# Performance work log

Measured on AMD Instinct MI355X. Metric: run time of the kernel, lower is better.

The kernel has to match this reference:

```python
"""Hybrid decoder trunk: DEPTH layers, each with parallel head groups (S5 diagonal SSM + causal multi-scale pooling).

Per layer (pre-RMSNorm on every sub-layer, plain residual adds):
  h = x + 0.5 * SwiGLU_1(norm(x))                                  # macaron half-step FFN (before mixing)
  z = norm(h) @ W_in                                               # one combined input projection (D -> D)
  z_ssm = z[..., :512]  -> S5 (32 groups x 16 ch, 64-dim complex state each), Re(C s) + D u, GLU
  z_pool = z[..., 512:] -> 4 groups x 128 ch, trailing means over 2/4/8/16 positions minus token,
                           per-group linear map, per-channel scale
  h = h + concat(ssm_out, pool_out) @ W_out                        # one output projection
  h = h + 0.5 * SwiGLU_2(norm(h))                                  # macaron half-step FFN (after mixing)
  h = h + sigmoid(norm(h) @ W_gate) * (p[i] @ W_ple)               # gated per-layer input embedding
Output: final RMSNorm.

Inputs: x (BATCH, SEQ, D_MODEL) f32, p (DEPTH, BATCH, SEQ, 256) f32, per-layer weights stacked on a
leading DEPTH axis. Output: (BATCH, SEQ, D_MODEL).
"""
import math
import jax, jax.numpy as jnp
from jax import lax

D_MODEL = 1024
BATCH = 16
SEQ = 4096
DEPTH = 4

PLE_DIM = 256
D_FF = 2816
MIX_WIDTH = D_MODEL
SSM_WIDTH = MIX_WIDTH // 2
POOL_WIDTH = MIX_WIDTH - SSM_WIDTH
SSM_GROUP_CH = 16
SSM_GROUPS = SSM_WIDTH // SSM_GROUP_CH
SSM_STATE = 64
POOL_WINDOWS = (2, 4, 8, 16)
POOL_GROUP_CH = POOL_WIDTH // len(POOL_WINDOWS)
EPS = 1e-6
DT_MIN = 1e-3
DT_MAX = 1e-1


def rms_norm(x, g):
    x32 = x.astype(jnp.float32)
    y = x32 * lax.rsqrt(jnp.mean(x32 * x32, axis=-1, keepdims=True) + EPS)
    return (y * g.astype(jnp.float32)).astype(x.dtype)


def swiglu(x, wi, wo):
    gu = x @ wi
    g, u = jnp.split(gu, 2, axis=-1)
    return (jax.nn.silu(g) * u) @ wo


def _ssm_combine(e1, e2):
    a1, b1 = e1
    a2, b2 = e2
    return a1 * a2, a2 * b1 + b2


def s5_mixer(u, lam_re, lam_im, log_dt, b_re, b_im, c_re, c_im, d_skip, w_glu):
    """u: (B, L, SSM_WIDTH). Groups of 16 channels drive one 64-dim complex diagonal state (MIMO)."""
    bsz, seq, _ = u.shape
    f32 = jnp.float32
    u32 = u.astype(f32)
    ug = u32.reshape(bsz, seq, SSM_GROUPS, SSM_GROUP_CH)
    lam = lax.complex(lam_re.astype(f32), lam_im.astype(f32))
    dt = jnp.exp(log_dt.astype(f32))[:, None]
    lam_bar = jnp.exp(lam * dt)
    b = lax.complex(b_re.astype(f32), b_im.astype(f32))
    b_bar = ((lam_bar - 1.0) / lam)[..., None] * b
    bu = jnp.einsum('blgh,gph->blgp', ug.astype(jnp.complex64), b_bar)
    a = jnp.broadcast_to(lam_bar[None, None], (1, seq, SSM_GROUPS, SSM_STATE))
    _, states = lax.associative_scan(_ssm_combine, (a, bu), axis=1)
    c = lax.complex(c_re.astype(f32), c_im.astype(f32))
    y = jnp.real(jnp.einsum('blgp,ghp->blgh', states, c)).reshape(bsz, seq, SSM_WIDTH)
    y = y + d_skip.astype(f32) * u32
    y = jax.nn.gelu(y)
    y = y * jax.nn.sigmoid(y @ w_glu.astype(f32))
    return y.astype(u.dtype)


def pool_mixer(u, w_pool, scale):
    """u: (B, L, POOL_WIDTH). Causal trailing mean per group (window 2/4/8/16) minus token."""
    bsz, seq, _ = u.shape
    u32 = u.astype(jnp.float32)
    cs = lax.cumsum(u32, axis=1)
    count = jnp.arange(1, seq + 1, dtype=jnp.float32)[:, None]
    outs = []
    for gi, win in enumerate(POOL_WINDOWS):
        sl = slice(gi * POOL_GROUP_CH, (gi + 1) * POOL_GROUP_CH)
        cg = cs[..., sl]
        prev = jnp.pad(cg, ((0, 0), (win, 0), (0, 0)))[:, :seq]
        mean = (cg - prev) / jnp.minimum(count, float(win))
        outs.append((mean - u32[..., sl]) @ w_pool[gi].astype(jnp.float32))
    y = jnp.concatenate(outs, axis=-1) * scale.astype(jnp.float32)
    return y.astype(u.dtype)


def setup_inputs(seed: int = 0) -> dict:
    key = jax.random.key(seed)
    ks = jax.random.split(key, 32)
    f32 = jnp.float32
    nrm = lambda k, shape, s: jax.random.normal(k, shape, f32) * s
    n_idx = jnp.arange(SSM_STATE, dtype=f32)
    lam_re = -0.5 + nrm(ks[0], (DEPTH, SSM_GROUPS, SSM_STATE), 0.01)
    lam_im = math.pi * n_idx[None, None, :] + nrm(ks[1], (DEPTH, SSM_GROUPS, SSM_STATE), 0.01)
    log_dt = jax.random.uniform(ks[2], (DEPTH, SSM_GROUPS), f32, math.log(DT_MIN), math.log(DT_MAX))
    return {
        "x": nrm(ks[3], (BATCH, SEQ, D_MODEL), 1.0),
        "p": nrm(ks[4], (DEPTH, BATCH, SEQ, PLE_DIM), 1.0),
        "ffn1_norm": 1.0 + nrm(ks[5], (DEPTH, D_MODEL), 0.02),
        "ffn1_wi": nrm(ks[6], (DEPTH, D_MODEL, 2 * D_FF), D_MODEL ** -0.5),
        "ffn1_wo": nrm(ks[7], (DEPTH, D_FF, D_MODEL), D_FF ** -0.5),
        "mix_norm": 1.0 + nrm(ks[8], (DEPTH, D_MODEL), 0.02),
        "w_in": nrm(ks[9], (DEPTH, D_MODEL, MIX_WIDTH), D_MODEL ** -0.5),
        "ssm_lambda_re": lam_re,
        "ssm_lambda_im": lam_im,
        "ssm_log_dt": log_dt,
        "ssm_b_re": nrm(ks[10], (DEPTH, SSM_GROUPS, SSM_STATE, SSM_GROUP_CH), (2.0 * SSM_GROUP_CH) ** -0.5),
        "ssm_b_im": nrm(ks[11], (DEPTH, SSM_GROUPS, SSM_STATE, SSM_GROUP_CH), (2.0 * SSM_GROUP_CH) ** -0.5),
        "ssm_c_re": nrm(ks[12], (DEPTH, SSM_GROUPS, SSM_GROUP_CH, SSM_STATE), (2.0 * SSM_STATE) ** -0.5),
        "ssm_c_im": nrm(ks[13], (DEPTH, SSM_GROUPS, SSM_GROUP_CH, SSM_STATE), (2.0 * SSM_STATE) ** -0.5),
        "ssm_d": nrm(ks[14], (DEPTH, SSM_WIDTH), 1.0),
        "ssm_w_glu": nrm(ks[15], (DEPTH, SSM_WIDTH, SSM_WIDTH), SSM_WIDTH ** -0.5),
        "pool_w": nrm(ks[16], (DEPTH, len(POOL_WINDOWS), POOL_GROUP_CH, POOL_GROUP_CH), POOL_GROUP_CH ** -0.5),
        "pool_scale": 1.0 + nrm(ks[17], (DEPTH, POOL_WIDTH), 0.02),
        "w_out": nrm(ks[18], (DEPTH, MIX_WIDTH, D_MODEL), MIX_WIDTH ** -0.5),
        "ffn2_norm": 1.0 + nrm(ks[19], (DEPTH, D_MODEL), 0.02),
        "ffn2_wi": nrm(ks[20], (DEPTH, D_MODEL, 2 * D_FF), D_MODEL ** -0.5),
        "ffn2_wo": nrm(ks[21], (DEPTH, D_FF, D_MODEL), D_FF ** -0.5),
        "ple_norm": 1.0 + nrm(ks[22], (DEPTH, D_MODEL), 0.02),
        "ple_w_gate": nrm(ks[23], (DEPTH, D_MODEL, D_MODEL), D_MODEL ** -0.5),
        "ple_w_proj": nrm(ks[24], (DEPTH, PLE_DIM, D_MODEL), PLE_DIM ** -0.5),
        "final_norm": 1.0 + nrm(ks[25], (D_MODEL,), 0.02),
    }


def reference(x, p, ffn1_norm, ffn1_wi, ffn1_wo, mix_norm, w_in,
              ssm_lambda_re, ssm_lambda_im, ssm_log_dt, ssm_b_re, ssm_b_im, ssm_c_re, ssm_c_im,
              ssm_d, ssm_w_glu, pool_w, pool_scale, w_out,
              ffn2_norm, ffn2_wi, ffn2_wo, ple_norm, ple_w_gate, ple_w_proj, final_norm):
    h = x
    for i in range(DEPTH):
        h = h + 0.5 * swiglu(rms_norm(h, ffn1_norm[i]), ffn1_wi[i], ffn1_wo[i])
        z = rms_norm(h, mix_norm[i]) @ w_in[i]
        y_ssm = s5_mixer(z[..., :SSM_WIDTH], ssm_lambda_re[i], ssm_lambda_im[i], ssm_log_dt[i],
                         ssm_b_re[i], ssm_b_im[i], ssm_c_re[i], ssm_c_im[i], ssm_d[i], ssm_w_glu[i])
        y_pool = pool_mixer(z[..., SSM_WIDTH:], pool_w[i], pool_scale[i])
        h = h + jnp.concatenate([y_ssm, y_pool], axis=-1) @ w_out[i]
        h = h + 0.5 * swiglu(rms_norm(h, ffn2_norm[i]), ffn2_wi[i], ffn2_wo[i])
        gate = jax.nn.sigmoid((rms_norm(h, ple_norm[i]) @ ple_w_gate[i]).astype(jnp.float32))
        h = h + (gate * (p[i] @ ple_w_proj[i]).astype(jnp.float32)).astype(h.dtype)
    return rms_norm(h, final_norm)
```

## Files before the change

### kernel.hip

```cpp
#include <hip/hip_runtime.h>
#include <hip/hip_cooperative_groups.h>
#include <cstdio>
namespace cg = cooperative_groups;

#define LAS __attribute__((address_space(3)))
typedef unsigned short bf16_t;
typedef short bf16x8 __attribute__((ext_vector_type(8)));
typedef float f32x4 __attribute__((ext_vector_type(4)));
typedef float f32x2 __attribute__((ext_vector_type(2)));
typedef unsigned u32x4 __attribute__((ext_vector_type(4)));
typedef unsigned u32x2 __attribute__((ext_vector_type(2)));

constexpr int TT = 65536;
constexpr int SEQ = 4096;
constexpr int DM = 1024;
constexpr int FF = 2816;
constexpr int NLAYER = 4;
constexpr int NTHREADS = 512;
constexpr int STAGE_LDS = 131072;
constexpr int RS_LDS = 24576;
constexpr int LDS_BYTES = STAGE_LDS + RS_LDS;

constexpr size_t WS_HB0 = 0;
constexpr size_t WS_HB1 = 134217728ull;
// ... 142 lines not shown
#pragma unroll
            for (int m = 0; m < 4; ++m)
#pragma unroll
                for (int n = 0; n < 2; ++n) acc[a][b][m][n] = (f32x4){0.f, 0.f, 0.f, 0.f};
    bf16x8 At[4][2], B0[2][2], B1[2][2];
    const char* cA = (const char*)g.A + (size_t)cur.pm * tstep; const char* cB = (const char*)g.Bt + (size_t)cur.pn * tstep;
    PG8_STAGE(PG8_SB(0, 0), cB, voffB); PG8_STAGE(PG8_SA(0, 0), cA, voffA); PG8_STAGE(PG8_SB(0, 1), cB + hstep, voffB); PG8_STAGE(PG8_SA(0, 1), cA + hstep, voffA);
    if (wr == 1) PG8_BAR;
    PG8_WAIT_V(4); PG8_BAR;
    PG8_STAGE(PG8_SB(1, 0), cB + kstep, voffB); PG8_STAGE(PG8_SA(1, 0), cA + kstep, voffA); PG8_STAGE(PG8_SB(1, 1), cB + hstep + kstep, voffB);
    PG8_WAIT_V(6); PG8_BAR;
    for (;;) {
        const bool has_next = S.next(ui + 1, nxt);
        const char* nA = has_next ? (const char*)g.A + (size_t)nxt.pm * tstep : cA; const char* nB = has_next ? (const char*)g.Bt + (size_t)nxt.pn * tstep : cB;
#pragma nounroll
        for (int t = 0; t < nt; t += 2) {
            const bool last = (t == nt - 2);
            const char* a1 = cA + (size_t)(t + 1) * kstep;
            const char* a2 = last ? nA : cA + (size_t)(t + 2) * kstep; const char* b2 = last ? nB : cB + (size_t)(t + 2) * kstep;
            const char* a3 = a2 + kstep; const char* b3 = b2 + kstep;
            PG8_LDB(B0, 0, 0); PG8_SCHED; PG8_LDA(At, 0, 0); PG8_STAGE(PG8_SA(1, 1), a1 + hstep, voffA);
            PG8_WAIT_L(8); PG8_BAR; PG8_WAIT_L(0); PG8_MMA(0, 0, At, B0); PG8_BAR; PG8_SCHED;
            PG8_LDB(B1, 0, 1); PG8_STAGE(PG8_SB(0, 0), b2, voffB);
            PG8_BAR; PG8_WAIT_L(0); PG8_MMA(0, 1, At, B1); PG8_BAR;
            PG8_LDA(At, 0, 1); PG8_STAGE(PG8_SA(0, 0), a2, voffA);
            PG8_BAR; PG8_WAIT_L(0); PG8_MMA(1, 0, At, B0); PG8_BAR; PG8_SCHED;
            PG8_STAGE(PG8_SB(0, 1), b2 + hstep, voffB);
            PG8_WAIT_V(6); PG8_BAR; PG8_MMA(1, 1, At, B1); PG8_BAR;
            PG8_LDB(B0, 1, 0); PG8_SCHED; PG8_LDA(At, 1, 0); PG8_STAGE(PG8_SA(0, 1), a2 + hstep, voffA);
            PG8_WAIT_L(8); PG8_BAR; PG8_WAIT_L(0); PG8_MMA(0, 0, At, B0); PG8_BAR; PG8_SCHED;
            PG8_LDB(B1, 1, 1); PG8_STAGE(PG8_SB(1, 0), b3, voffB);
            PG8_BAR; PG8_WAIT_L(0); PG8_MMA(0, 1, At, B1); PG8_BAR;
            PG8_LDA(At, 1, 1); PG8_STAGE(PG8_SA(1, 0), a3, voffA);
            PG8_BAR; PG8_WAIT_L(0); PG8_MMA(1, 0, At, B0); PG8_BAR; PG8_SCHED;
            PG8_STAGE(PG8_SB(1, 1), b3 + hstep, voffB);
            PG8_WAIT_V(6); PG8_BAR; PG8_MMA(1, 1, At, B1); PG8_BAR;
        }
        E(acc, cur, ui, wr, wc, fr, fq);
        if (!has_next) break;
#pragma unroll
        for (int a = 0; a < 2; ++a)
#pragma unroll
            for (int b = 0; b < 2; ++b)
#pragma unroll
                for (int m = 0; m < 4; ++m)
#pragma unroll
                    for (int n = 0; n < 2; ++n) acc[a][b][m][n] = (f32x4){0.f, 0.f, 0.f, 0.f};
        cur = nxt; cA = nA; cB = nB; ++ui;
    }
    PG8_WAIT_V(0);
    if (wr == 0) PG8_BAR;
    PG8_BAR;
#undef PG8_SA
#undef PG8_SB
#undef PG8_STAGE
#undef PG8_LDA
#undef PG8_LDB
#undef PG8_MMA
#undef PG8_WAIT_V
#undef PG8_WAIT_L
#undef PG8_BAR
#undef PG8_SCHED
}
}
using pg8::Unit;
typedef f32x4 AccT[2][2][4][2];

__device__ __forceinline__ size_t tn_slot(int pm, int pn, int wave, int ai, int m, int bj) { return ((size_t)((pm * 4 + pn) * 8 + wave) * 16 + (ai * 4 + m) * 2 + bj); }
__device__ __forceinline__ size_t tn_index(int row, int col) {
    const int pm = row >> 8, rl = row & 255, pn = col >> 8, cl = col & 255;
    const int ai = rl >> 7, wr = (rl >> 6) & 1, m = (rl >> 4) & 3, fr = rl & 15, bj = cl >> 7, wc = (cl >> 5) & 3, fq = (cl >> 3) & 3, e = cl & 7;
    return (tn_slot(pm, pn, wr * 4 + wc, ai, m, bj) * 64 + fq * 16 + fr) * 8 + e;
}
struct EpiSwiGLU {
    bf16_t* O; const LAS float* rs;
    __device__ __forceinline__ void operator()(const AccT& acc, const Unit& u, int ui, int wr, int wc, int fr, int fq) const {
        const int col = u.pn * 128 + wc * 32 + 8 * fq;
#pragma unroll
        for (int ai = 0; ai < 2; ++ai)
#pragma unroll
            for (int m = 0; m < 4; ++m) {
                const int rl = ai * 128 + wr * 64 + m * 16 + fr; const float r = rs[((u.pm >> 3) & 3) * 256 + rl];
                const float nr = -1.4426950408889634f * r, r2 = r * r;
                unsigned w[4];
#pragma unroll
                for (int n = 0; n < 2; ++n)
#pragma unroll
                    for (int hlf = 0; hlf < 2; ++hlf) {
                        const f32x2 a = {acc[ai][0][m][n][2 * hlf], acc[ai][0][m][n][2 * hlf + 1]}, b = {acc[ai][1][m][n][2 * hlf], acc[ai][1][m][n][2 * hlf + 1]};
                        const f32x2 t = a * nr;
                        f32x2 d; d.x = __builtin_amdgcn_exp2f(t.x); d.y = __builtin_amdgcn_exp2f(t.y); d = d + 1.0f;
                        f32x2 q; q.x = __builtin_amdgcn_rcpf(d.x); q.y = __builtin_amdgcn_rcpf(d.y);
                        const f32x2 o = ((a * b) * r2) * q;
                        w[n * 2 + hlf] = cvt_pk_bf16(o.x, o.y);
                    }
                u32x4 wv; wv.x = w[0]; wv.y = w[1]; wv.z = w[2]; wv.w = w[3];
                *GP(u32x4, O + (size_t)(u.pm * 256 + rl) * FF + col) = wv;
            }
    }
};
template <int MODE> struct EpiH {
    const bf16_t* hin; bf16_t* hout; unsigned char* lo; float* ssp; float alpha; const bf16_t* proj; const LAS float* rs;
    template <int NM> __device__ __forceinline__ void round(const AccT& acc, const Unit& u, int ai, int m0, int wr, int wc, int fr, int fq) const {
        u32x4 hv[NM][2], pv[NM][2]; u32x2 lv[NM][2];
#pragma unroll
        for (int mm = 0; mm < NM; ++mm) {
            const int rl = ai * 128 + wr * 64 + (m0 + mm) * 16 + fr;
            const size_t off = (size_t)(u.pm * 256 + rl) * DM + u.pn * 256 + wc * 32 + 8 * fq;
#pragma unroll
            for (int bj = 0; bj < 2; ++bj) {
                const size_t tn = (tn_slot(u.pm, u.pn, wr * 4 + wc, ai, m0 + mm, bj) * 64 + fq * 16 + fr) * 8;
                hv[mm][bj] = *GP(const u32x4, hin + off + bj * 128); lv[mm][bj] = *GP(const u32x2, lo + tn);
                if (MODE == 1) pv[mm][bj] = *GP(const u32x4, proj + tn);
            }
        }
#pragma unroll
        for (int mm = 0; mm < NM; ++mm) {
            const int m = m0 + mm;
            const int rl = ai * 128 + wr * 64 + m * 16 + fr; const int row = u.pm * 256 + rl;
            const size_t off = (size_t)row * DM + u.pn * 256 + wc * 32 + 8 * fq;
            float r = 1.f; if (MODE == 1) r = rs[((u.pm >> 3) & 3) * 256 + rl];
            f32x2 ss2 = {0.f, 0.f};
#pragma unroll
            for (int bj = 0; bj < 2; ++bj) {
                const u32x4 H = hv[mm][bj]; const u32x2 L = lv[mm][bj];
                unsigned wh[4], wl[2] = {0u, 0u};
#pragma unroll
                for (int p = 0; p < 4; ++p) {
                    const unsigned hw = (p == 0) ? H.x : (p == 1) ? H.y : (p == 2) ? H.z : H.w;
                    const f32x2 a2 = {acc[ai][bj][m][p >> 1][2 * (p & 1)], acc[ai][bj][m][p >> 1][2 * (p & 1) + 1]};
                    f32x2 d;
                    if (MODE == 0) d = a2 * alpha;
                    else { const unsigned pw = (p == 0) ? pv[mm][bj].x : (p == 1) ? pv[mm][bj].y : (p == 2) ? pv[mm][bj].z : pv[mm][bj].w;
                        const f32x2 t = a2 * (-1.4426950408889634f * r);
                        f32x2 e; e.x = __builtin_amdgcn_exp2f(t.x); e.y = __builtin_amdgcn_exp2f(t.y); e = e + 1.0f;
                        f32x2 q; q.x = __builtin_amdgcn_rcpf(e.x); q.y = __builtin_amdgcn_rcpf(e.y);
                        d = q * (f32x2){bflo(pw), bfhi(pw)}; }
                    const f32x2 h2 = {bflo(hw), bfhi(hw)};
                    const int lw = (int)((p < 2) ? L.x : L.y);
                    const f32x2 l2 = (p & 1) ? __builtin_amdgcn_cvt_pk_f32_fp8(lw, true) : __builtin_amdgcn_cvt_pk_f32_fp8(lw, false);
                    const f32x2 o = __builtin_elementwise_fma(l2, (f32x2){1.0f / 512.0f, 1.0f / 512.0f}, h2 + d);
                    const unsigned w = cvt_pk_bf16(o.x, o.y); wh[p] = w;
                    const f32x2 rem = (o - (f32x2){bflo(w), bfhi(w)}) * 512.0f;
                    wl[p >> 1] = (p & 1) ? (unsigned)__builtin_amdgcn_cvt_pk_fp8_f32(rem.x, rem.y, (int)wl[p >> 1], true) : (unsigned)__builtin_amdgcn_cvt_pk_fp8_f32(rem.x, rem.y, (int)wl[p >> 1], false);
                    ss2 = __builtin_elementwise_fma(o, o, ss2);
                }
                *GP(u32x4, hout + off + bj * 128) = (u32x4){wh[0], wh[1], wh[2], wh[3]}; *GP(u32x2, lo + (tn_slot(u.pm, u.pn, wr * 4 + wc, ai, m, bj) * 64 + fq * 16 + fr) * 8) = (u32x2){wl[0], wl[1]};
            }
            float ss = ss2.x + ss2.y;
            ss += __shfl_xor(ss, 16); ss += __shfl_xor(ss, 32);
            if (fq == 0) *GP(float, ssp + (size_t)(u.pn * 4 + wc) * TT + row) = ss;
        }
        asm volatile("" ::: "memory");
    }
    __device__ __forceinline__ void operator()(const AccT& acc, const Unit& u, int ui, int wr, int wc, int fr, int fq) const {
        if (MODE == 0) { round<4>(acc, u, 0, 0, wr, wc, fr, fq); round<4>(acc, u, 1, 0, wr, wc, fr, fq); }
        else { round<2>(acc, u, 0, 0, wr, wc, fr, fq); round<2>(acc, u, 0, 2, wr, wc, fr, fq); round<2>(acc, u, 1, 0, wr, wc, fr, fq); round<2>(acc, u, 1, 2, wr, wc, fr, fq); }
    }
};
struct EpiZ {
    bf16_t* Z; const LAS float* rs;
    __device__ __forceinline__ void operator()(const AccT& acc, const Unit& u, int ui, int wr, int wc, int fr, int fq) const {
#pragma unroll
        for (int ai = 0; ai < 2; ++ai)
#pragma unroll
            for (int m = 0; m < 4; ++m) {
                const int rl = ai * 128 + wr * 64 + m * 16 + fr; const float r = rs[((u.pm >> 3) & 3) * 256 + rl];
                bf16_t* p = Z + (size_t)(u.pm * 256 + rl) * DM + u.pn * 256 + wc * 32 + 8 * fq;
#pragma unroll
                for (int bj = 0; bj < 2; ++bj) { const f32x4 a0 = acc[ai][bj][m][0] * r, a1 = acc[ai][bj][m][1] * r;
                    u32x4 w; w.x = cvt_pk_bf16(a0[0], a0[1]); w.y = cvt_pk_bf16(a0[2], a0[3]); w.z = cvt_pk_bf16(a1[0], a1[1]); w.w = cvt_pk_bf16(a1[2], a1[3]);
                    *GP(u32x4, p + bj * 128) = w; }
            }
    }
};
struct EpiGLU {
    const bf16_t* Y; bf16_t* MIX;
    __device__ __forceinline__ void operator()(const AccT& acc, const Unit& u, int ui, int wr, int wc, int fr, int fq) const {
#pragma unroll
        for (int ai = 0; ai < 2; ++ai) {
            u32x4 yv[4][2];
#pragma unroll
            for (int m = 0; m < 4; ++m)
#pragma unroll
                for (int bj = 0; bj < 2; ++bj) yv[m][bj] = *GP(const u32x4, Y + (size_t)(u.pm * 256 + ai * 128 + wr * 64 + m * 16 + fr) * 512 + u.pn * 256 + bj * 128 + wc * 32 + 8 * fq);
#pragma unroll
            for (int m = 0; m < 4; ++m) {
                const int row = u.pm * 256 + ai * 128 + wr * 64 + m * 16 + fr;
#pragma unroll
                for (int bj = 0; bj < 2; ++bj) {
                    const int col = u.pn * 256 + bj * 128 + wc * 32 + 8 * fq;
                    const u32x4 y = yv[m][bj];
                    const f32x4 a0 = acc[ai][bj][m][0], a1 = acc[ai][bj][m][1];
                    u32x4 w;
                    w.x = cvt_pk_bf16(bflo(y.x) * fsigmoid(a0[0]), bfhi(y.x) * fsigmoid(a0[1]));
                    w.y = cvt_pk_bf16(bflo(y.y) * fsigmoid(a0[2]), bfhi(y.y) * fsigmoid(a0[3]));
                    w.z = cvt_pk_bf16(bflo(y.z) * fsigmoid(a1[0]), bfhi(y.z) * fsigmoid(a1[1]));
                    w.w = cvt_pk_bf16(bflo(y.w) * fsigmoid(a1[2]), bfhi(y.w) * fsigmoid(a1[3]));
                    *GP(u32x4, MIX + (size_t)row * DM + col) = w;
                }
            }
            asm volatile("" ::: "memory");
        }
    }
};
struct EpiProj {
    bf16_t* O;
    __device__ __forceinline__ void operator()(const AccT& acc, const Unit& u, int ui, int wr, int wc, int fr, int fq) const {
#pragma unroll
        for (int ai = 0; ai < 2; ++ai)
#pragma unroll
            for (int m = 0; m < 4; ++m) {
#pragma unroll
                for (int bj = 0; bj < 2; ++bj) {
                    const f32x4 a0 = acc[ai][bj][m][0], a1 = acc[ai][bj][m][1];
                    u32x4 w; w.x = cvt_pk_bf16(a0[0], a0[1]); w.y = cvt_pk_bf16(a0[2], a0[3]); w.z = cvt_pk_bf16(a1[0], a1[1]); w.w = cvt_pk_bf16(a1[2], a1[3]);
                    *GP(u32x4, O + (tn_slot(u.pm, u.pn, wr * 4 + wc, ai, m, bj) * 64 + fq * 16 + fr) * 8) = w;
                }
            }
    }
};

__device__ __forceinline__ void build_rs(LAS float* rs, const float* ssp) {
    int tid = threadIdx.x, c = blockIdx.x; asm volatile("" : "+v"(tid), "+s"(c));
#pragma unroll
    for (int e2 = 0; e2 < 2; ++e2) {
        const int e = tid + e2 * NTHREADS, slot = e >> 8, t = e & 255;
        const int pm = 32 * (c & 7) + 8 * slot + ((c >> 3) & 7); const int row = pm * 256 + t; float sacc = 0.f;
#pragma unroll
        for (int q = 0; q < 16; ++q) sacc += *GP(const float, ssp + (size_t)q * TT + row);
        rs[slot * 256 + t] = 1.0f / sqrtf(sacc * (1.0f / 1024.0f) + 1e-6f);
    }
    __syncthreads();
}

__device__ __forceinline__ void convT_tile(const float* src, int ldsrc, const float* sc, bf16_t* dst, int dstld, int k0, int n0, int swiglu, LAS float* t) {
    const int tid = threadIdx.x;
    { const int r = tid >> 6, c4 = (tid & 63) * 4;
      int ncol = n0 + c4; if (swiglu) { const int blk = n0 >> 8; ncol = (c4 < 128) ? (128 * blk + c4) : (FF + 128 * blk + (c4 - 128)); }
      f32x4 v[8]; float sv[8];
#pragma unroll
      for (int i = 0; i < 8; ++i) { const int rr = r + 8 * i; v[i] = *(const f32x4*)(src + (size_t)(k0 + rr) * ldsrc + ncol); sv[i] = sc ? sc[k0 + rr] : 1.0f; }
#pragma unroll
      for (int i = 0; i < 8; ++i) { const int rr = r + 8 * i; t[rr * 257 + c4 + 0] = v[i][0] * sv[i]; t[rr * 257 + c4 + 1] = v[i][1] * sv[i]; t[rr * 257 + c4 + 2] = v[i][2] * sv[i]; t[rr * 257 + c4 + 3] = v[i][3] * sv[i]; } }
    __syncthreads();
    { const int nn = tid >> 1, kh = (tid & 1) * 32;
#pragma unroll
      for (int q = 0; q < 4; ++q) { float v[8];
#pragma unroll
          for (int j = 0; j < 8; ++j) v[j] = t[(kh + q * 8 + j) * 257 + nn];
          u32x4 w; w.x = cvt_pk_bf16(v[0], v[1]); w.y = cvt_pk_bf16(v[2], v[3]); w.z = cvt_pk_bf16(v[4], v[5]); w.w = cvt_pk_bf16(v[6], v[7]);
          *(u32x4*)(dst + (size_t)(n0 + nn) * dstld + k0 + kh + q * 8) = w; } }
    __syncthreads();
}
__device__ __forceinline__ void convT(const float* src, int ldsrc, const float* sc, bf16_t* dst, int dstld, int Krows, int Ncols, int swiglu, LAS float* t, int& base) {
    const int G = gridDim.x, nkt = Krows / 64, ntiles = nkt * (Ncols / 256);
    int first = ((int)blockIdx.x - (base % G) + G) % G;
    for (int idx = first; idx < ntiles; idx += G) {
        const int kt = idx % nkt, ntile = idx / nkt;
        convT_tile(src, ldsrc, sc, dst, dstld, kt * 64, ntile * 256, swiglu, t);
    }
    base += ntiles;
}
__device__ __forceinline__ void conv_poolout(const float* pw, const float* pscale, const float* wout, bf16_t* dst, LAS float* t, int& base) {
    const int G = gridDim.x, tid = threadIdx.x, ntiles = 8 * 16;
    int first = ((int)blockIdx.x - (base % G) + G) % G;
    for (int idx = first; idx < ntiles; idx += G) {
        const int k0 = (idx & 7) * 64, n0 = (idx >> 3) * 64;
        const int tn = tid & 63, tk = tid >> 6; const int kb = k0 + tk * 8; const int gi = kb >> 7, kk0 = kb & 127;
        float a[8];
#pragma unroll
        for (int i = 0; i < 8; ++i) a[i] = 0.f;
        const float* pwg = pw + (size_t)gi * 128 * 128 + (size_t)kk0 * 128;
        for (int m = 0; m < 128; ++m) {
            const float w = wout[(size_t)(512 + gi * 128 + m) * DM + n0 + tn] * pscale[gi * 128 + m];
#pragma unroll
            for (int i = 0; i < 8; ++i) a[i] += pwg[i * 128 + m] * w;
        }
#pragma unroll
        for (int i = 0; i < 8; ++i) t[(tk * 8 + i) * 65 + tn] = a[i];
        __syncthreads();
        { const int nn = tid >> 3, k8 = (tid & 7) * 8; float v[8];
#pragma unroll
          for (int j = 0; j < 8; ++j) v[j] = t[(k8 + j) * 65 + nn];
          u32x4 w; w.x = cvt_pk_bf16(v[0], v[1]); w.y = cvt_pk_bf16(v[2], v[3]); w.z = cvt_pk_bf16(v[4], v[5]); w.w = cvt_pk_bf16(v[6], v[7]);
          *(u32x4*)(dst + (size_t)(n0 + nn) * DM + 512 + k0 + k8) = w; }
        __syncthreads();
    }
    base += ntiles;
}

__device__ __forceinline__ void dsincos(double th, double& s, double& c) {
    const double k = rint(th * 0.63661977236758134308);
    const double r = (th - k * 1.57079632679489655800) - k * 6.123233995736766e-17;
    const double r2 = r * r;
    const double sp = r * (1.0 + r2 * (-1.0 / 6 + r2 * (1.0 / 120 + r2 * (-1.0 / 5040 + r2 * (1.0 / 362880 + r2 * (-1.0 / 39916800 + r2 * (1.0 / 6227020800.0)))))));
    const double cp = 1.0 + r2 * (-0.5 + r2 * (1.0 / 24 + r2 * (-1.0 / 720 + r2 * (1.0 / 40320 + r2 * (-1.0 / 3628800 + r2 * (1.0 / 479001600.0 + r2 * (-1.0 / 87178291200.0)))))));
    const int q = ((int)k) & 3;
    s = (q == 0) ? sp : (q == 1) ? cp : (q == 2) ? -sp : -cp;
    c = (q == 0) ? cp : (q == 1) ? -sp : (q == 2) ? -cp : sp;
}

__device__ void prologue(const Params& P, LAS unsigned char* lds) {
    const int tid = threadIdx.x, lane = tid & 63, wave = tid >> 6, G = gridDim.x;
    unsigned char* ws = P.ws;
    {
        const float* x = P.in[0]; bf16_t* hb = (bf16_t*)(ws + WS_HB0); unsigned char* lo = ws + WS_LO; float* ssp = (float*)(ws + WS_SSP0);
        for (int row = blockIdx.x * 8 + wave; row < TT; row += G * 8) {
            float ss = 0.f;
#pragma unroll
            for (int q = 0; q < 4; ++q) { const f32x4 v = *(const f32x4*)(x + (size_t)row * DM + q * 256 + lane * 4);
                ss += (v[0] * v[0] + v[1] * v[1]) + (v[2] * v[2] + v[3] * v[3]);
                u32x2 w; w.x = cvt_pk_bf16(v[0], v[1]); w.y = cvt_pk_bf16(v[2], v[3]); *(u32x2*)(hb + (size_t)row * DM + q * 256 + lane * 4) = w;
                *(unsigned*)(lo + tn_index(row, q * 256 + lane * 4)) = lo_pack4(v[0] - bflo(w.x), v[1] - bfhi(w.x), v[2] - bflo(w.y), v[3] - bfhi(w.y)); }
#pragma unroll
            for (int o = 32; o >= 1; o >>= 1) ss += __shfl_xor(ss, o);
            if (lane < 16) ssp[(size_t)lane * TT + row] = (lane == 0) ? ss : 0.f;
        }
    }
    {
        LAS float* t = (LAS float*)lds; int base = 0;
        for (int l = 0; l < NLAYER; ++l) {
            bf16_t* W = (bf16_t*)(ws + WS_W) + (size_t)l * LW;
            convT(P.in[3] + (size_t)l * DM * 2 * FF, 2 * FF, P.in[2] + l * DM, W + W_WI1, DM, DM, 2 * FF, 1, t, base);
            convT(P.in[4] + (size_t)l * FF * DM, DM, nullptr, W + W_WO1, FF, FF, DM, 0, t, base);
            convT(P.in[6] + (size_t)l * DM * DM, DM, P.in[5] + l * DM, W + W_WIN, DM, DM, DM, 0, t, base);
            convT(P.in[15] + (size_t)l * 512 * 512, 512, nullptr, W + W_GLU, 512, 512, 512, 0, t, base);
            convT(P.in[18] + (size_t)l * DM * DM, DM, nullptr, W + W_OUT, DM, 512, DM, 0, t, base);
            conv_poolout(P.in[16] + (size_t)l * 4 * 128 * 128, P.in[17] + l * 512, P.in[18] + (size_t)l * DM * DM, W + W_OUT, t, base);
            convT(P.in[20] + (size_t)l * DM * 2 * FF, 2 * FF, P.in[19] + l * DM, W + W_WI2, DM, DM, 2 * FF, 1, t, base);
            convT(P.in[21] + (size_t)l * FF * DM, DM, nullptr, W + W_WO2, FF, FF, DM, 0, t, base);
            convT(P.in[23] + (size_t)l * DM * DM, DM, P.in[22] + l * DM, W + W_GATE, DM, DM, DM, 0, t, base);
            convT(P.in[24] + (size_t)l * 256 * DM, DM, nullptr, W + W_PLE, 256, 256, DM, 0, t, base);
        }
    }
    {
        const int gt = blockIdx.x * NTHREADS + tid, nthr = G * NTHREADS;
        for (int it = gt; it < NLAYER * 2048; it += nthr) {
            const int l = it >> 11, gp = it & 2047, g = gp >> 6;
            const double lr = P.in[7][it], li = P.in[8][it]; const double dt = (double)expf(P.in[9][l * 32 + g]);
            double sn, cs; dsincos(li * dt, sn, cs); const double mag = (double)expf((float)(lr * dt));
            const float ar = (float)(mag * cs), ai = (float)(mag * sn);
            unsigned char* sb = ws + WS_SSM + (size_t)l * SSM_LBYTES;
            ((float*)(sb + SSM_LAMB))[gp * 2] = ar; ((float*)(sb + SSM_LAMB))[gp * 2 + 1] = ai;
            double pr = ar, pi = ai;
#pragma unroll
            for (int s = 0; s < 10; ++s) { const double nr = pr * pr - pi * pi, ni = 2.0 * pr * pi; pr = nr; pi = ni; }
            ((float*)(sb + SSM_LAMB1K))[gp * 2] = (float)pr; ((float*)(sb + SSM_LAMB1K))[gp * 2 + 1] = (float)pi;
            const double nr = mag * cs - 1.0, ni = mag * sn, den = lr * lr + li * li;
            const double qr = (nr * lr + ni * li) / den, qi = (ni * lr - nr * li) / den;
            bf16_t* Bf = (bf16_t*)(sb + SSM_BFRAG) + (size_t)g * 8 * 64 * 4;
            const float* bre = P.in[10] + (size_t)it * 16; const float* bim = P.in[11] + (size_t)it * 16;
            const int p = gp & 63, tq = p >> 4, frr = p & 15;
#pragma unroll
            for (int hh = 0; hh < 16; ++hh) { const double br = bre[hh], bi = bim[hh]; const int ln = (hh >> 2) * 16 + frr, i = hh & 3;
                Bf[((size_t)tq * 64 + ln) * 4 + i] = f2bf((float)(qr * br - qi * bi)); Bf[((size_t)(tq + 4) * 64 + ln) * 4 + i] = f2bf((float)(qr * bi + qi * br)); }
        }
        for (int it = gt; it < NLAYER * 32 * 4 * 64 * 8; it += nthr) {
            const int i = it & 7, ln = (it >> 3) & 63, kt = (it >> 9) & 3, g = (it >> 11) & 31, l = it >> 16;
            const int hh = ln & 15, k = 32 * kt + 8 * (ln >> 4) + i, p = k >> 1;
            const size_t ci = (((size_t)l * 32 + g) * 16 + hh) * 64 + p;
            const float v = (k & 1) ? -P.in[13][ci] : P.in[12][ci];
            ((bf16_t*)(ws + WS_SSM + (size_t)l * SSM_LBYTES + SSM_CFRAG))[it & 65535] = f2bf(v);
        }
    }
}

__device__ __forceinline__ void conv_p(const Params& P, int l) {
    const float* src = P.in[1] + (size_t)l * TT * 256; bf16_t* dst = (bf16_t*)(P.ws + WS_PB);
    const size_t n8 = (size_t)TT * 256 / 8, stride = (size_t)gridDim.x * NTHREADS;
    size_t i = (size_t)blockIdx.x * NTHREADS + threadIdx.x;
    for (; i + 3 * stride < n8; i += 4 * stride) {
        f32x4 a[4], b[4];
#pragma unroll
        for (int q = 0; q < 4; ++q) { a[q] = *(const f32x4*)(src + (i + q * stride) * 8); b[q] = *(const f32x4*)(src + (i + q * stride) * 8 + 4); }
#pragma unroll
        for (int q = 0; q < 4; ++q) { u32x4 w; w.x = cvt_pk_bf16(a[q][0], a[q][1]); w.y = cvt_pk_bf16(a[q][2], a[q][3]); w.z = cvt_pk_bf16(b[q][0], b[q][1]); w.w = cvt_pk_bf16(b[q][2], b[q][3]);
            *(u32x4*)(dst + (i + q * stride) * 8) = w; }
    }
    for (; i < n8; i += stride) {
        const f32x4 a = *(const f32x4*)(src + i * 8), b = *(const f32x4*)(src + i * 8 + 4);
        u32x4 w; w.x = cvt_pk_bf16(a[0], a[1]); w.y = cvt_pk_bf16(a[2], a[3]); w.z = cvt_pk_bf16(b[0], b[1]); w.w = cvt_pk_bf16(b[2], b[3]);
        *(u32x4*)(dst + i * 8) = w;
    }
}

typedef short bf16x4 __attribute__((ext_vector_type(4)));
template <int PASS> __device__ void ssm_pass(const Params& P, int l, LAS unsigned char* lds) {
    int tid = threadIdx.x; asm volatile("" : "+v"(tid));
    const int lane = tid & 63, wave = __builtin_amdgcn_readfirstlane(tid >> 6), G = gridDim.x, fr = lane & 15, fq = lane >> 4;
    unsigned char* ws = P.ws;
    const bf16_t* z = (const bf16_t*)(ws + WS_BIG + BIG_Z); float* E = (float*)(ws + WS_BIG + BIG_E); bf16_t* ypre = (bf16_t*)(ws + WS_BIG + BIG_YPRE);
    const unsigned char* sb = ws + WS_SSM + (size_t)l * SSM_LBYTES;
    const float* lamb = (const float*)(sb + SSM_LAMB); const float* lamb1k = (const float*)(sb + SSM_LAMB1K);
    const bf16_t* Bfrag = (const bf16_t*)(sb + SSM_BFRAG); const bf16_t* Cfrag = (const bf16_t*)(sb + SSM_CFRAG); const float* dskip = P.in[14] + l * 512;
    LAS unsigned char* BU = lds + wave * 12800;
    LAS unsigned char* SI = BU + 8448;
    for (int unit = blockIdx.x; unit < 256; unit += G) {
        const int b = unit >> 4, r = (unit >> 2) & 3, g = (unit & 3) * 8 + wave;
        const size_t tok0 = (size_t)b * SEQ + r * 1024;
        const f32x2 a = *(const f32x2*)(lamb + (g * 64 + lane) * 2);
        bf16x4 bf[8];
#pragma unroll
        for (int t = 0; t < 8; ++t) bf[t] = *(const bf16x4*)(Bfrag + ((size_t)(g * 8 + t) * 64 + lane) * 4);
        float sr = 0.f, si = 0.f;
        bf16x8 cf[4]; f32x4 dd;
        if (PASS == 2) {
            const f32x2 a1k = *(const f32x2*)(lamb1k + (g * 64 + lane) * 2);
            for (int rr = 0; rr < r; ++rr) { const f32x2 e = *(const f32x2*)(E + ((size_t)((b * 32 + g) * 4 + rr) * 64 + lane) * 2);
                const float nr = a1k.x * sr - a1k.y * si + e.x, ni = a1k.x * si + a1k.y * sr + e.y; sr = nr; si = ni; }
#pragma unroll
            for (int kt = 0; kt < 4; ++kt) cf[kt] = *(const bf16x8*)(Cfrag + ((size_t)(g * 4 + kt) * 64 + lane) * 8);
            dd = *(const f32x4*)(dskip + g * 16 + 4 * fq);
        }
        f32x2 sv = {sr, si}; const f32x2 axx = {a.x, a.x}, ayn = {-a.y, a.y};
        const bf16_t* zrow = z + (tok0 + fr) * DM + g * 16 + 4 * fq;
        u32x2 ucur = *(const u32x2*)zrow;
#pragma nounroll
        for (int mt = 0; mt < 64; ++mt) {
            u32x2 unext = ucur; if (mt < 63) unext = *(const u32x2*)(zrow + (size_t)(mt + 1) * 16 * DM);
            const bf16x4 af = __builtin_bit_cast(bf16x4, ucur);
            f32x4 d[8];
#pragma unroll
            for (int t = 0; t < 8; ++t) d[t] = __builtin_amdgcn_mfma_f32_16x16x16bf16_1k(af, bf[t], (f32x4){0.f, 0.f, 0.f, 0.f}, 0, 0, 0);
#pragma unroll
            for (int tq = 0; tq < 4; ++tq)
#pragma unroll
                for (int j = 0; j < 4; ++j) *(LAS f32x2*)(BU + (4 * fq + j) * 528 + (16 * tq + fr) * 8) = (f32x2){d[tq][j], d[tq + 4][j]};
            asm volatile("s_waitcnt lgkmcnt(0)" ::: "memory");
#pragma unroll
            for (int j = 0; j < 16; ++j) {
                const f32x2 bu = *(const LAS f32x2*)(BU + j * 528 + lane * 8);
                sv = __builtin_elementwise_fma(ayn, __builtin_shufflevector(sv, sv, 1, 0), __builtin_elementwise_fma(axx, sv, bu));
                if (PASS == 2) *(LAS unsigned*)(SI + j * 272 + lane * 4) = cvt_pk_bf16(sv.x, sv.y);
            }
            if (PASS == 2) {
                asm volatile("s_waitcnt lgkmcnt(0)" ::: "memory");
                f32x4 acc = (f32x4){0.f, 0.f, 0.f, 0.f};
#pragma unroll
                for (int kt = 0; kt < 4; ++kt) { const bf16x8 sv = *(const LAS bf16x8*)(SI + fr * 272 + (32 * kt + 8 * fq) * 2);
                    acc = __builtin_amdgcn_mfma_f32_16x16x32_bf16(cf[kt], sv, acc, 0, 0, 0); }
                const size_t tok = tok0 + 16 * mt + fr;
                float o[4];
                const float uf[4] = {bflo(ucur.x), bfhi(ucur.x), bflo(ucur.y), bfhi(ucur.y)};
#pragma unroll
                for (int j = 0; j < 4; ++j) { const float y = acc[j] + dd[j] * uf[j]; o[j] = y * fsigmoid(1.5957691216057308f * (y + 0.044715f * y * y * y)); }
                u32x2 w; w.x = cvt_pk_bf16(o[0], o[1]); w.y = cvt_pk_bf16(o[2], o[3]);
                *(u32x2*)(ypre + tok * 512 + g * 16 + 4 * fq) = w;
            }
            asm volatile("" ::: "memory");
            ucur = unext;
        }
        if (PASS == 1) *(f32x2*)(E + ((size_t)((b * 32 + g) * 4 + r) * 64 + lane) * 2) = sv;
    }
}

__device__ __forceinline__ float bf2f(bf16_t v) { return __uint_as_float(((unsigned)v) << 16); }
template <int W> __device__ __forceinline__ void pool_round2(const bf16_t* zpa, bf16_t* mpa, const bf16_t* zpb, bf16_t* mpb, int t0) {
    float a[W - 1 + 16], c[W - 1 + 16];
#pragma unroll
    for (int i = 0; i < W - 1 + 16; ++i) { const int t = t0 - (W - 1) + i; a[i] = (t >= 0) ? bf2f(zpa[(size_t)t * DM]) : 0.f; c[i] = (t >= 0) ? bf2f(zpb[(size_t)t * DM]) : 0.f; }
    float sa = 0.f, sc = 0.f;
#pragma unroll
    for (int i = 0; i < W - 1; ++i) { sa += a[i]; sc += c[i]; }
#pragma unroll
    for (int j = 0; j < 16; ++j) {
        const int t = t0 + j; const float va = a[W - 1 + j], vc = c[W - 1 + j]; sa += va; sc += vc;
        const float inv = 1.0f / (float)((t + 1 < W) ? t + 1 : W);
        mpa[(size_t)t * DM] = f2bf(sa * inv - va); mpb[(size_t)t * DM] = f2bf(sc * inv - vc);
        sa -= a[j]; sc -= c[j];
    }
}
__device__ void pool_phase(const Params& P) {
    int tid = threadIdx.x; asm volatile("" : "+v"(tid));
    const int G = gridDim.x; unsigned char* ws = P.ws;
    const bf16_t* z = (const bf16_t*)(ws + WS_BIG + BIG_Z); bf16_t* mix = (bf16_t*)(ws + WS_BIG + BIG_MIX);
    const int ch = tid, gi = __builtin_amdgcn_readfirstlane(ch >> 7);
    for (int q = blockIdx.x; q < 2048; q += G) {
        const int t0 = (q & 255) * 16, b0 = (q >> 8) * 2;
        const bf16_t* zpa = z + (size_t)b0 * SEQ * DM + 512 + ch; bf16_t* mpa = mix + (size_t)b0 * SEQ * DM + 512 + ch;
        const bf16_t* zpb = zpa + (size_t)SEQ * DM; bf16_t* mpb = mpa + (size_t)SEQ * DM;
        if (gi == 0) pool_round2<2>(zpa, mpa, zpb, mpb, t0); else if (gi == 1) pool_round2<4>(zpa, mpa, zpb, mpb, t0); else if (gi == 2) pool_round2<8>(zpa, mpa, zpb, mpb, t0); else pool_round2<16>(zpa, mpa, zpb, mpb, t0);
    }
}

__device__ void final_norm(const Params& P, const float* ssp, const bf16_t* hi, const unsigned char* lo) {
    const int tid = threadIdx.x, lane = tid & 63, wave = tid >> 6, G = gridDim.x;
    float* out = P.out; const float* fn = P.in[25];
    f32x4 w[4];
#pragma unroll
    for (int q = 0; q < 4; ++q) w[q] = *(const f32x4*)(fn + q * 256 + lane * 4);
    for (int row = blockIdx.x * 8 + wave; row < TT; row += G * 8) {
        float ss = (lane < 16) ? ssp[(size_t)lane * TT + row] : 0.f;
        u32x2 hv[4]; unsigned lv[4];
#pragma unroll
        for (int q = 0; q < 4; ++q) { hv[q] = *(const u32x2*)(hi + (size_t)row * DM + q * 256 + lane * 4); lv[q] = *(const unsigned*)(lo + tn_index(row, q * 256 + lane * 4)); }
#pragma unroll
        for (int o = 32; o >= 1; o >>= 1) ss += __shfl_xor(ss, o);
        const float r = 1.0f / sqrtf(ss * (1.0f / 1024.0f) + 1e-6f);
#pragma unroll
        for (int q = 0; q < 4; ++q) { const f32x4 v = (f32x4){bflo(hv[q].x), bfhi(hv[q].x), bflo(hv[q].y), bfhi(hv[q].y)} + lo_unpack4(lv[q]);
            *(f32x4*)(out + (size_t)row * DM + q * 256 + lane * 4) = v * r * w[q]; }
    }
}

__global__ void __launch_bounds__(NTHREADS, 2) mega_fwd(Params P) {
    extern __shared__ __attribute__((aligned(16))) unsigned char lds_raw[];
    LAS unsigned char* lds = (LAS unsigned char*)lds_raw;
    LAS float* rs = (LAS float*)(lds + STAGE_LDS);
    cg::grid_group grid = cg::this_grid();
#ifndef PHMASK
#define PHMASK 0xFFFF
#endif
#define HBC(l) ((bf16_t*)(wsb + (((l) & 1) ? WS_HB1 : WS_HB0)))
#define HBN(l) ((bf16_t*)(wsb + (((l) & 1) ? WS_HB0 : WS_HB1)))
#define SSPC(l) ((float*)(wsb + (((l) & 1) ? WS_SSP1 : WS_SSP0)))
#define SSPN(l) ((float*)(wsb + (((l) & 1) ? WS_SSP0 : WS_SSP1)))
#define WL(l) ((const bf16_t*)(wsb + WS_W) + (size_t)(l) * LW)
#define BIGP(T_, off) ((T_*)(wsb + WS_BIG + (off)))
#define LOP ((unsigned char*)(wsb + WS_LO))
    volatile LAS unsigned* xbst = (volatile LAS unsigned*)(lds + LDS_BYTES - 16);
    if (threadIdx.x < 4) xbst[threadIdx.x] = 0u;
    __syncthreads();
    const XcdBarrier xbar = xcd_barrier_post((unsigned*)(P.ws + WS_BAR), xbst);
    if (PHMASK & 1) prologue(P, lds);
    grid.sync();

    for (int ph = 0; ph < NLAYER * 11; ++ph) {
        const int l = ph / 11, k = ph - l * 11;
#ifndef REPK
#define REPK -1
#define REPN 1
#endif
        for (int rep = 0; rep < ((k == REPK) ? REPN : 1); ++rep) {
        int G = gridDim.x, cid = blockIdx.x; unsigned char* wsb = P.ws; asm volatile("" : "+s"(G), "+s"(cid), "+s"(wsb));
        switch (k) {
        case 0: if (PHMASK & 2) {
            pg8::RevOrder S; S.init(TT, 2 * FF, G, cid); build_rs(rs, SSPC(l));
            pg8::Gemm g{HBC(l), WL(l) + W_WI1, TT, 2 * FF, DM}; EpiSwiGLU E{BIGP(bf16_t, BIG_HID), rs}; pg8::gemm_phase(lds, g, S, E); } break;
        case 1: if (PHMASK & 4) {
            pg8::StaticOrder S; S.init(TT, DM, G, cid);
            pg8::Gemm g{BIGP(bf16_t, BIG_HID), WL(l) + W_WO1, TT, DM, FF}; EpiH<0> E{HBC(l), HBC(l), LOP, SSPC(l), 0.5f, nullptr, rs}; pg8::gemm_phase(lds, g, S, E); } break;
        case 2: if (PHMASK & 8) {
            pg8::RevOrder S; S.init(TT, DM, G, cid); build_rs(rs, SSPC(l));
            pg8::Gemm g{HBC(l), WL(l) + W_WIN, TT, DM, DM}; EpiZ E{BIGP(bf16_t, BIG_Z), rs}; pg8::gemm_phase(lds, g, S, E); } break;
        case 3: if (PHMASK & 16) {
            ssm_pass<1>(P, l, lds); pool_phase(P); conv_p(P, l); } break;
        case 4: if (PHMASK & 32) {
            ssm_pass<2>(P, l, lds); } break;
        case 5: if (PHMASK & 64) {
            pg8::StaticOrder S; S.init(TT, 512, G, cid);
            pg8::Gemm g{BIGP(bf16_t, BIG_YPRE), WL(l) + W_GLU, TT, 512, 512}; EpiGLU E{BIGP(bf16_t, BIG_YPRE), BIGP(bf16_t, BIG_MIX)}; pg8::gemm_phase(lds, g, S, E); } break;
        case 6: if (PHMASK & 128) {
            pg8::RevOrder S; S.init(TT, DM, G, cid);
            pg8::Gemm g{BIGP(bf16_t, BIG_MIX), WL(l) + W_OUT, TT, DM, DM}; EpiH<0> E{HBC(l), HBC(l), LOP, SSPC(l), 1.0f, nullptr, rs}; pg8::gemm_phase(lds, g, S, E); } break;
        case 7: if (PHMASK & 256) {
            pg8::StaticOrder S; S.init(TT, 2 * FF, G, cid); build_rs(rs, SSPC(l));
            pg8::Gemm g{HBC(l), WL(l) + W_WI2, TT, 2 * FF, DM}; EpiSwiGLU E{BIGP(bf16_t, BIG_HID), rs}; pg8::gemm_phase(lds, g, S, E); } break;
        case 8: if (PHMASK & 512) {
            pg8::RevOrder S; S.init(TT, DM, G, cid);
            pg8::Gemm g{BIGP(bf16_t, BIG_HID), WL(l) + W_WO2, TT, DM, FF}; EpiH<0> E{HBC(l), HBC(l), LOP, SSPC(l), 0.5f, nullptr, rs}; pg8::gemm_phase(lds, g, S, E); } break;
        case 9: if (PHMASK & 1024) {
            pg8::StaticOrder S; S.init(TT, DM, G, cid); build_rs(rs, SSPC(l));
            pg8::Gemm g{(const bf16_t*)(wsb + WS_PB), WL(l) + W_PLE, TT, DM, 256}; EpiProj E{BIGP(bf16_t, BIG_PROJ)}; pg8::gemm_phase(lds, g, S, E); } break;
        default: if (PHMASK & 1024) {
            pg8::StaticOrder S; S.init(TT, DM, G, cid);
            pg8::Gemm g{HBC(l), WL(l) + W_GATE, TT, DM, DM}; EpiH<1> E{HBC(l), HBN(l), LOP, SSPN(l), 1.0f, BIGP(bf16_t, BIG_PROJ), rs}; pg8::gemm_phase(lds, g, S, E); } break;
        }
        if (k != 9) xcd_barrier(xbar);
        }
    }
    if (PHMASK & 0x800) final_norm(P, (const float*)(P.ws + ((NLAYER & 1) ? WS_SSP1 : WS_SSP0)), (const bf16_t*)(P.ws + ((NLAYER & 1) ? WS_HB1 : WS_HB0)), (const unsigned char*)(P.ws + WS_LO));
}

extern "C" void kernel_launch(void* const* d_in, const int* in_sizes, int n_in, void* d_out, int out_size, void* d_ws, size_t ws_size, hipStream_t stream) {
    static int grid_blocks = 0;
    if (!grid_blocks) {
        int dev = 0, cus = 0, per_cu = 0;
        hipGetDevice(&dev);
        hipDeviceGetAttribute(&cus, hipDeviceAttributeMultiprocessorCount, dev);
        if (hipFuncSetAttribute((const void*)mega_fwd, hipFuncAttributeMaxDynamicSharedMemorySize, LDS_BYTES) != hipSuccess) fprintf(stderr, "hipFuncSetAttribute failed\n");
        if (hipOccupancyMaxActiveBlocksPerMultiprocessor(&per_cu, (const void*)mega_fwd, NTHREADS, LDS_BYTES) != hipSuccess || per_cu < 1) { per_cu = 1; (void)hipGetLastError(); }
        grid_blocks = cus * 1;
        if (ws_size < WS_END) fprintf(stderr, "workspace too small: %zu < %zu\n", ws_size, (size_t)WS_END);
    }
    Params p{};
    for (int i = 0; i < 26; ++i) p.in[i] = (const float*)d_in[i];
    p.out = (float*)d_out; p.ws = (unsigned char*)d_ws;
    if (hipMemsetAsync((char*)d_ws + WS_BAR, 0, 16384, stream) != hipSuccess) fprintf(stderr, "memset of barrier words failed\n");
    void* args[] = {&p};
    hipError_t e = hipLaunchCooperativeKernel((void*)mega_fwd, dim3(grid_blocks), dim3(NTHREADS), args, LDS_BYTES, stream);
    if (e != hipSuccess) fprintf(stderr, "cooperative launch failed: %s (grid %d)\n", hipGetErrorString(e), grid_blocks);
}
```

Measured before the change: 12.46 ms.

## Tile prologue conversion and final norm over GEMM tile order with fragment-native lo layout

The prologue's x-to-bf16/lo split and the final RMSNorm now walk the same 256x256 tile schedule (StaticOrder) and per-wave fragment mapping that the GEMM epilogues use, instead of one wave per row. Each lane now handles 8 contiguous elements per access. The lo residuals are written and read through tn_slot fragment slots rather than tn_index. The final norm reads per-row inverse RMS from build_rs in LDS. The aim is wider, more coalesced accesses and better locality for the lo buffer, and the final-norm reduction is done once per row via rs instead of per wave. The risk is that the new lo layout and ssp partial layout must exactly match what the downstream GEMM epilogues expect.

```diff
diff --git a/kernel.hip b/kernel.hip
--- a/kernel.hip
+++ b/kernel.hip
@@ -468,21 +468,31 @@
 }
 
 __device__ void prologue(const Params& P, LAS unsigned char* lds) {
-    const int tid = threadIdx.x, lane = tid & 63, wave = tid >> 6, G = gridDim.x;
+    int tid = threadIdx.x; asm volatile("" : "+v"(tid));
+    const int lane = tid & 63, wave = tid >> 6, G = gridDim.x;
     unsigned char* ws = P.ws;
     {
         const float* x = P.in[0]; bf16_t* hb = (bf16_t*)(ws + WS_HB0); unsigned char* lo = ws + WS_LO; float* ssp = (float*)(ws + WS_SSP0);
-        for (int row = blockIdx.x * 8 + wave; row < TT; row += G * 8) {
-            float ss = 0.f;
-#pragma unroll
-            for (int q = 0; q < 4; ++q) { const f32x4 v = *(const f32x4*)(x + (size_t)row * DM + q * 256 + lane * 4);
-                ss += (v[0] * v[0] + v[1] * v[1]) + (v[2] * v[2] + v[3] * v[3]);
-                u32x2 w; w.x = cvt_pk_bf16(v[0], v[1]); w.y = cvt_pk_bf16(v[2], v[3]); *(u32x2*)(hb + (size_t)row * DM + q * 256 + lane * 4) = w;
-                *(unsigned*)(lo + tn_index(row, q * 256 + lane * 4)) = lo_pack4(v[0] - bflo(w.x), v[1] - bfhi(w.x), v[2] - bflo(w.y), v[3] - bfhi(w.y)); }
-#pragma unroll
-            for (int o = 32; o >= 1; o >>= 1) ss += __shfl_xor(ss, o);
-            if (lane < 16) ssp[(size_t)lane * TT + row] = (lane == 0) ? ss : 0.f;
-        }
+        const int wid = __builtin_amdgcn_readfirstlane(wave), wr = wid >> 2, wc = wid & 3, fr = lane & 15, fq = lane >> 4;
+        pg8::StaticOrder S; S.init(TT, DM, G, (int)blockIdx.x); Unit u;
+        for (int i = 0; S.next(i, u); ++i)
+#pragma unroll
+            for (int ai = 0; ai < 2; ++ai)
+#pragma unroll
+                for (int m = 0; m < 4; ++m) {
+                    const int rl = ai * 128 + wr * 64 + m * 16 + fr, row = u.pm * 256 + rl; float ss = 0.f;
+#pragma unroll
+                    for (int bj = 0; bj < 2; ++bj) {
+                        const size_t off = (size_t)row * DM + u.pn * 256 + bj * 128 + wc * 32 + 8 * fq;
+                        const f32x4 v0 = *(const f32x4*)(x + off), v1 = *(const f32x4*)(x + off + 4);
+                        u32x4 w; w.x = cvt_pk_bf16(v0[0], v0[1]); w.y = cvt_pk_bf16(v0[2], v0[3]); w.z = cvt_pk_bf16(v1[0], v1[1]); w.w = cvt_pk_bf16(v1[2], v1[3]);
+                        u32x2 wl; wl.x = lo_pack4(v0[0] - bflo(w.x), v0[1] - bfhi(w.x), v0[2] - bflo(w.y), v0[3] - bfhi(w.y)); wl.y = lo_pack4(v1[0] - bflo(w.z), v1[1] - bfhi(w.z), v1[2] - bflo(w.w), v1[3] - bfhi(w.w));
+                        *(u32x4*)(hb + off) = w; *(u32x2*)(lo + (tn_slot(u.pm, u.pn, wid, ai, m, bj) * 64 + lane) * 8) = wl;
+                        ss += (v0[0] * v0[0] + v0[1] * v0[1]) + (v0[2] * v0[2] + v0[3] * v0[3]) + (v1[0] * v1[0] + v1[1] * v1[1]) + (v1[2] * v1[2] + v1[3] * v1[3]);
+                    }
+                    ss += __shfl_xor(ss, 16); ss += __shfl_xor(ss, 32);
+                    if (fq == 0) ssp[(size_t)(u.pn * 4 + wc) * TT + row] = ss;
+                }
     }
     {
         LAS float* t = (LAS float*)lds; int base = 0;
@@ -650,23 +660,29 @@
     }
 }
 
-__device__ void final_norm(const Params& P, const float* ssp, const bf16_t* hi, const unsigned char* lo) {
-    const int tid = threadIdx.x, lane = tid & 63, wave = tid >> 6, G = gridDim.x;
+__device__ void final_norm(const Params& P, const LAS float* rs, const bf16_t* hi, const unsigned char* lo) {
+    int tid = threadIdx.x; asm volatile("" : "+v"(tid));
+    const int lane = tid & 63, wid = __builtin_amdgcn_readfirstlane(tid >> 6), wr = wid >> 2, wc = wid & 3, fr = lane & 15, fq = lane >> 4;
     float* out = P.out; const float* fn = P.in[25];
-    f32x4 w[4];
-#pragma unroll
-    for (int q = 0; q < 4; ++q) w[q] = *(const f32x4*)(fn + q * 256 + lane * 4);
-    for (int row = blockIdx.x * 8 + wave; row < TT; row += G * 8) {
-        float ss = (lane < 16) ? ssp[(size_t)lane * TT + row] : 0.f;
-        u32x2 hv[4]; unsigned lv[4];
-#pragma unroll
-        for (int q = 0; q < 4; ++q) { hv[q] = *(const u32x2*)(hi + (size_t)row * DM + q * 256 + lane * 4); lv[q] = *(const unsigned*)(lo + tn_index(row, q * 256 + lane * 4)); }
-#pragma unroll
-        for (int o = 32; o >= 1; o >>= 1) ss += __shfl_xor(ss, o);
-        const float r = 1.0f / sqrtf(ss * (1.0f / 1024.0f) + 1e-6f);
-#pragma unroll
-        for (int q = 0; q < 4; ++q) { const f32x4 v = (f32x4){bflo(hv[q].x), bfhi(hv[q].x), bflo(hv[q].y), bfhi(hv[q].y)} + lo_unpack4(lv[q]);
-            *(f32x4*)(out + (size_t)row * DM + q * 256 + lane * 4) = v * r * w[q]; }
+    pg8::StaticOrder S; S.init(TT, DM, (int)gridDim.x, (int)blockIdx.x); Unit u;
+    for (int i = 0; S.next(i, u); ++i) {
+        f32x4 w[2][2];
+#pragma unroll
+        for (int bj = 0; bj < 2; ++bj) { w[bj][0] = *(const f32x4*)(fn + u.pn * 256 + bj * 128 + wc * 32 + 8 * fq); w[bj][1] = *(const f32x4*)(fn + u.pn * 256 + bj * 128 + wc * 32 + 8 * fq + 4); }
+#pragma unroll
+        for (int ai = 0; ai < 2; ++ai)
+#pragma unroll
+            for (int m = 0; m < 4; ++m) {
+                const int rl = ai * 128 + wr * 64 + m * 16 + fr, row = u.pm * 256 + rl; const float r = rs[((u.pm >> 3) & 3) * 256 + rl];
+#pragma unroll
+                for (int bj = 0; bj < 2; ++bj) {
+                    const size_t off = (size_t)row * DM + u.pn * 256 + bj * 128 + wc * 32 + 8 * fq;
+                    const u32x4 H = *(const u32x4*)(hi + off); const u32x2 L = *(const u32x2*)(lo + (tn_slot(u.pm, u.pn, wid, ai, m, bj) * 64 + lane) * 8);
+                    const f32x4 o0 = ((f32x4){bflo(H.x), bfhi(H.x), bflo(H.y), bfhi(H.y)} + lo_unpack4(L.x)) * r * w[bj][0];
+                    const f32x4 o1 = ((f32x4){bflo(H.z), bfhi(H.z), bflo(H.w), bfhi(H.w)} + lo_unpack4(L.y)) * r * w[bj][1];
+                    *(f32x4*)(out + off) = o0; *(f32x4*)(out + off + 4) = o1;
+                }
+            }
     }
 }
 
@@ -736,7 +752,7 @@
         if (k != 9) xcd_barrier(xbar);
         }
     }
-    if (PHMASK & 0x800) final_norm(P, (const float*)(P.ws + ((NLAYER & 1) ? WS_SSP1 : WS_SSP0)), (const bf16_t*)(P.ws + ((NLAYER & 1) ? WS_HB1 : WS_HB0)), (const unsigned char*)(P.ws + WS_LO));
+    if (PHMASK & 0x800) { build_rs(rs, (const float*)(P.ws + ((NLAYER & 1) ? WS_SSP1 : WS_SSP0))); final_norm(P, rs, (const bf16_t*)(P.ws + ((NLAYER & 1) ? WS_HB1 : WS_HB0)), (const unsigned char*)(P.ws + WS_LO)); }
 }
 
 extern "C" void kernel_launch(void* const* d_in, const int* in_sizes, int n_in, void* d_out, int out_size, void* d_ws, size_t ws_size, hipStream_t stream) {
```

Result: no change. 12.41 ms (-0.4%).
